# Performance work log

Measured on AMD Instinct MI355X. Metric: run time of the kernel, lower is better.

Reference implementation:

```python
import math
import jax, jax.numpy as jnp
from jax import lax
import numpy as np

D_MODEL = 1024
BATCH = 8
SEQ = 8192
DEPTH = 2

GRID_W = 64
CTX_LEN = 256
N_BRANCH = 3
BRANCH_W = 1024
Q_BLOCK = 128
EPS = 1e-6
ROPE_BASE = 10000.0
NEG_INF = -1e30

MLA_HEADS = 8
MLA_NOPE = 64
MLA_ROPE = 32
MLA_V = 128
MLA_Q_RANK = 384
MLA_KV_RANK = 256

DIFF_HEADS = 8
DIFF_HD = 64
DIFF_V = 2 * DIFF_HD

SWA_HEADS = 16
SWA_KV_HEADS = 4
SWA_GROUP = SWA_HEADS // SWA_KV_HEADS
SWA_HD = 64
WINDOW = 128

IN_SPLITS = (MLA_Q_RANK, MLA_KV_RANK, MLA_ROPE,
             DIFF_HEADS * 2 * DIFF_HD, DIFF_HEADS * 2 * DIFF_HD, DIFF_HEADS * DIFF_V,
             SWA_HEADS * SWA_HD, SWA_KV_HEADS * SWA_HD, SWA_KV_HEADS * SWA_HD,
             N_BRANCH * BRANCH_W, N_BRANCH * D_MODEL)
D_IN = sum(IN_SPLITS)


def rms_norm(x, g):
    xf = x.astype(jnp.float32)
    y = xf * lax.rsqrt(jnp.mean(xf * xf, axis=-1, keepdims=True) + EPS)
    return (y * g.astype(jnp.float32)).astype(x.dtype)


def split_cols(p):
    idx = np.cumsum(np.array(IN_SPLITS))[:-1].tolist()
    return jnp.split(p, idx, axis=-1)


def axial_rope_tables(row, col, rot_dim):
    n_freq = rot_dim // 4
    inv_freq = ROPE_BASE ** (-jnp.arange(n_freq, dtype=jnp.float32) / n_freq)
    ang = jnp.concatenate([row.astype(jnp.float32)[:, None] * inv_freq,
                           col.astype(jnp.float32)[:, None] * inv_freq], axis=-1)
    return jnp.cos(ang), jnp.sin(ang)


def apply_rope(x, cos, sin):
    half = x.shape[-1] // 2
    x1, x2 = x[..., :half], x[..., half:]
    cs = cos[:, None, :].astype(x.dtype)
    sn = sin[:, None, :].astype(x.dtype)
    return jnp.concatenate([x1 * cs - x2 * sn, x2 * cs + x1 * sn], axis=-1)


def sweep_query_blocks(fn, *qs):
    b, n = qs[0].shape[:2]
    nb = n // Q_BLOCK
    blocked = tuple(jnp.moveaxis(q.reshape(b, nb, Q_BLOCK, *q.shape[2:]), 1, 0) for q in qs)
    out = lax.map(lambda args: fn(*args), (jnp.arange(nb),) + blocked)
    out = jnp.moveaxis(out, 0, 1)
    return out.reshape(b, n, *out.shape[3:])


def dense_attend(q, k, v):
    s = jnp.einsum('bqhd,bkhd->bhqk', q * (q.shape[-1] ** -0.5), k)
    p = jax.nn.softmax(s.astype(jnp.float32), axis=-1).astype(v.dtype)
    return jnp.einsum('bhqk,bkhd->bqhd', p, v)


def diff_attend(q, k, v, lam):
    s = jnp.einsum('bqhmd,bkhmd->bhmqk', q * (DIFF_HD ** -0.5), k)
    p = jax.nn.softmax(s.astype(jnp.float32), axis=-1)
    a = (p[:, :, 0] - lam * p[:, :, 1]).astype(v.dtype)
    return jnp.einsum('bhqk,bkhd->bqhd', a, v)


def diff_post(o, subln, lam_init):
    b, n = o.shape[:2]
    return (rms_norm(o, subln) * (1.0 - lam_init)).reshape(b, n, DIFF_HEADS * DIFF_V)


def sink_softmax(sink, parts):
    b, h, g, q = parts[0].shape[:4]
    sk = jnp.broadcast_to(sink.astype(jnp.float32).reshape(1, h, g, 1, 1), (b, h, g, q, 1))
    p = jax.nn.softmax(jnp.concatenate([sk] + [s.astype(jnp.float32) for s in parts], axis=-1), axis=-1)
    out, off = [], 1
    for s in parts:
        out.append(p[..., off:off + s.shape[-1]])
        off += s.shape[-1]
    return out


def mla_heads(qc, kvc, kr, q_norm, w_uq, kv_norm, w_ukv, rope):
    b, n = qc.shape[:2]
    q = (rms_norm(qc, q_norm) @ w_uq).reshape(b, n, MLA_HEADS, MLA_NOPE + MLA_ROPE)
    kv = (rms_norm(kvc, kv_norm) @ w_ukv).reshape(b, n, MLA_HEADS, MLA_NOPE + MLA_V)
    q_nope, q_rot = q[..., :MLA_NOPE], q[..., MLA_NOPE:]
    k_nope, v = kv[..., :MLA_NOPE], kv[..., MLA_NOPE:]
    k_rot = kr[:, :, None, :]
    if rope is not None:
        q_rot = apply_rope(q_rot, *rope)
        k_rot = apply_rope(k_rot, *rope)
    k_rot = jnp.broadcast_to(k_rot, (b, n, MLA_HEADS, MLA_ROPE))
    return (jnp.concatenate([q_nope, q_rot], axis=-1), jnp.concatenate([k_nope, k_rot], axis=-1), v)


def diff_heads(q, k, v, rope):
    b, n = q.shape[:2]
    q = q.reshape(b, n, 2 * DIFF_HEADS, DIFF_HD)
    k = k.reshape(b, n, 2 * DIFF_HEADS, DIFF_HD)
    if rope is not None:
        q = apply_rope(q, *rope)
        k = apply_rope(k, *rope)
    return (q.reshape(b, n, DIFF_HEADS, 2, DIFF_HD), k.reshape(b, n, DIFF_HEADS, 2, DIFF_HD),
            v.reshape(b, n, DIFF_HEADS, DIFF_V))


def swa_heads(q, k, v, rope):
    b, n = q.shape[:2]
    q = q.reshape(b, n, SWA_HEADS, SWA_HD)
    k = k.reshape(b, n, SWA_KV_HEADS, SWA_HD)
    v = v.reshape(b, n, SWA_KV_HEADS, SWA_HD)
    if rope is not None:
        q = apply_rope(q, *rope)
        k = apply_rope(k, *rope)
    return q, k, v


def swa_latent(q, k, v, k_ctx, v_ctx, sink):
    b, n_seq = q.shape[:2]
    span = Q_BLOCK + 2 * WINDOW
    pad = ((0, 0), (WINDOW, WINDOW), (0, 0), (0, 0))
    kp, vp = jnp.pad(k, pad), jnp.pad(v, pad)

    def block(i, qb):
        start = i * Q_BLOCK
        kb = lax.dynamic_slice_in_dim(kp, start, span, axis=1)
        vb = lax.dynamic_slice_in_dim(vp, start, span, axis=1)
        qpos = start + jnp.arange(Q_BLOCK)
        kpos = start - WINDOW + jnp.arange(span)
        mask = (jnp.abs(qpos[:, None] - kpos[None, :]) <= WINDOW) & (kpos >= 0)[None, :] & (kpos < n_seq)[None, :]
        qg = qb.reshape(b, Q_BLOCK, SWA_KV_HEADS, SWA_GROUP, SWA_HD) * (SWA_HD ** -0.5)
        s_loc = jnp.where(mask, jnp.einsum('bqhgd,bkhd->bhgqk', qg, kb).astype(jnp.float32), NEG_INF)
        s_ctx = jnp.einsum('bqhgd,bkhd->bhgqk', qg, k_ctx)
        p_ctx, p_loc = sink_softmax(sink, (s_ctx, s_loc))
        o = (jnp.einsum('bhgqk,bkhd->bqhgd', p_ctx.astype(v.dtype), v_ctx)
             + jnp.einsum('bhgqk,bkhd->bqhgd', p_loc.astype(v.dtype), vb))
        return o.reshape(b, Q_BLOCK, SWA_HEADS * SWA_HD)

    return sweep_query_blocks(block, q)


def swa_context(q, k, v, sink):
    b, n = q.shape[:2]
    qg = q.reshape(b, n, SWA_KV_HEADS, SWA_GROUP, SWA_HD) * (SWA_HD ** -0.5)
    (p,) = sink_softmax(sink, (jnp.einsum('bqhgd,bkhd->bhgqk', qg, k),))
    o = jnp.einsum('bhgqk,bkhd->bqhgd', p.astype(v.dtype), v)
    return o.reshape(b, n, SWA_HEADS * SWA_HD)


def merge_branches(ys, z, gm, w_branch, w_out):
    terms = []
    for r, y in enumerate(ys):
        zr = z[..., r * BRANCH_W:(r + 1) * BRANCH_W]
        gr = gm[..., r * D_MODEL:(r + 1) * D_MODEL]
        terms.append(jax.nn.sigmoid(gr) * ((y * jax.nn.silu(zr)) @ w_branch[r]))
    return (terms[0] + terms[1] + terms[2]) @ w_out


def hybrid_layer(x, ctx, mod_lat, mod_ctx, rope_mla, rope_hd, norm_g, w_in,
                 mla_q_norm, mla_w_uq, mla_kv_norm, mla_w_ukv,
                 lam, lam_init, diff_subln, swa_sink, w_branch, w_out, need_ctx):
    shift, scale, gate = jnp.split(mod_lat[:, None, :], 3, axis=-1)
    shift_c, scale_c, gate_c = jnp.split(mod_ctx, 3, axis=-1)
    h_lat = rms_norm(x, norm_g) * (1.0 + scale) + shift
    h_ctx = rms_norm(ctx, norm_g) * (1.0 + scale_c) + shift_c
    qc_l, kvc_l, kr_l, dq_l, dk_l, dv_l, sq_l, sk_l, sv_l, z_l, gm_l = split_cols(h_lat @ w_in)
    qc_c, kvc_c, kr_c, dq_c, dk_c, dv_c, sq_c, sk_c, sv_c, z_c, gm_c = split_cols(h_ctx @ w_in)

    mq_l, mk_l, mv_l = mla_heads(qc_l, kvc_l, kr_l, mla_q_norm, mla_w_uq, mla_kv_norm, mla_w_ukv, rope_mla)
    mq_c, mk_c, mv_c = mla_heads(qc_c, kvc_c, kr_c, mla_q_norm, mla_w_uq, mla_kv_norm, mla_w_ukv, None)
    mk_all = jnp.concatenate([mk_c, mk_l], axis=1)
    mv_all = jnp.concatenate([mv_c, mv_l], axis=1)
    b, n = x.shape[:2]
    ya_l = sweep_query_blocks(lambda i, qb: dense_attend(qb, mk_all, mv_all), mq_l).reshape(b, n, BRANCH_W)

    dq_l, dk_l, dv_l = diff_heads(dq_l, dk_l, dv_l, rope_hd)
    dq_c, dk_c, dv_c = diff_heads(dq_c, dk_c, dv_c, None)
    dk_all = jnp.concatenate([dk_c, dk_l], axis=1)
    dv_all = jnp.concatenate([dv_c, dv_l], axis=1)
    yb_l = diff_post(sweep_query_blocks(lambda i, qb: diff_attend(qb, dk_all, dv_all, lam), dq_l),
                     diff_subln, lam_init)

    sq_l, sk_l, sv_l = swa_heads(sq_l, sk_l, sv_l, rope_hd)
    sq_c, sk_c, sv_c = swa_heads(sq_c, sk_c, sv_c, None)
    yc_l = swa_latent(sq_l, sk_l, sv_l, sk_c, sv_c, swa_sink)

    x = x + gate * merge_branches((ya_l, yb_l, yc_l), z_l, gm_l, w_branch, w_out)

    if need_ctx:
        bc, nc = ctx.shape[:2]
        ya_c = dense_attend(mq_c, mk_c, mv_c).reshape(bc, nc, BRANCH_W)
        yb_c = diff_post(diff_attend(dq_c, dk_c, dv_c, lam), diff_subln, lam_init)
        yc_c = swa_context(sq_c, sk_c, sv_c, swa_sink)
        ctx = ctx + gate_c * merge_branches((ya_c, yb_c, yc_c), z_c, gm_c, w_branch, w_out)
    return x, ctx


def setup_inputs(seed: int = 0) -> dict:
    key = jax.random.key(seed)
    ks = jax.random.split(key, 22)
    f32 = jnp.float32

    def nrm(k, shape, s):
        return jax.random.normal(k, shape, f32) * s

    L = DEPTH
    return {
        'x': nrm(ks[0], (BATCH, SEQ, D_MODEL), 1.0),
        'c': nrm(ks[1], (BATCH, D_MODEL), 1.0),
        'ctx': nrm(ks[2], (BATCH, CTX_LEN, D_MODEL), 1.0),
        'c_ctx': nrm(ks[3], (D_MODEL,), 1.0),
        'w_mod': nrm(ks[4], (L, D_MODEL, 3 * D_MODEL), D_MODEL ** -0.5),
        'b_mod': nrm(ks[5], (L, 3 * D_MODEL), 0.01),
        'norm_g': 1.0 + nrm(ks[6], (L, D_MODEL), 0.02),
        'w_in': nrm(ks[7], (L, D_MODEL, D_IN), D_MODEL ** -0.5),
        'mla_q_norm': 1.0 + nrm(ks[8], (L, MLA_Q_RANK), 0.02),
        'mla_w_uq': nrm(ks[9], (L, MLA_Q_RANK, MLA_HEADS * (MLA_NOPE + MLA_ROPE)), MLA_Q_RANK ** -0.5),
        'mla_kv_norm': 1.0 + nrm(ks[10], (L, MLA_KV_RANK), 0.02),
        'mla_w_ukv': nrm(ks[11], (L, MLA_KV_RANK, MLA_HEADS * (MLA_NOPE + MLA_V)), MLA_KV_RANK ** -0.5),
        'diff_lq1': nrm(ks[12], (L, DIFF_HD), 0.1),
        'diff_lk1': nrm(ks[13], (L, DIFF_HD), 0.1),
        'diff_lq2': nrm(ks[14], (L, DIFF_HD), 0.1),
        'diff_lk2': nrm(ks[15], (L, DIFF_HD), 0.1),
        'diff_subln': 1.0 + nrm(ks[16], (L, DIFF_V), 0.02),
        'swa_sink': nrm(ks[17], (L, SWA_HEADS), 0.5),
        'w_branch': nrm(ks[18], (L, N_BRANCH, BRANCH_W, D_MODEL), BRANCH_W ** -0.5),
        'w_out': nrm(ks[19], (L, D_MODEL, D_MODEL), D_MODEL ** -0.5),
        'final_norm': 1.0 + nrm(ks[20], (D_MODEL,), 0.02),
    }


def reference(x, c, ctx, c_ctx, w_mod, b_mod, norm_g, w_in, mla_q_norm, mla_w_uq, mla_kv_norm, mla_w_ukv,
              diff_lq1, diff_lk1, diff_lq2, diff_lk2, diff_subln, swa_sink, w_branch, w_out, final_norm):
    n_lat = x.shape[1]
    ROWS = n_lat // GRID_W
# ... rest of the reference not shown
```

## Files before the change

### kernel.hip

```cpp
#define AT_PV8 1
#define AT_NOSBAR 1
#define AT_PV8 1
#define AT_NOSBAR 1
#include <hip/hip_runtime.h>
#include <hip/hip_cooperative_groups.h>
#include <cstdio>
#include <cstdint>
namespace cg = cooperative_groups;

#define DI __device__ __forceinline__
#define LAS __attribute__((address_space(3)))
__device__ __forceinline__ int tid_l() { int t = threadIdx.x; asm volatile("" : "+v"(t)); return t; }
__device__ __forceinline__ int bid_l() { int b = blockIdx.x; asm volatile("" : "+s"(b)); return b; }
__device__ __forceinline__ int lnd(int x) { asm volatile("" : "+s"(x)); return x; }
__device__ __forceinline__ int grd_l() { int g = gridDim.x; asm volatile("" : "+s"(g)); return g; }
typedef unsigned short bf16_t;
typedef short bf16x8 __attribute__((ext_vector_type(8)));
typedef short s16x4 __attribute__((ext_vector_type(4)));
typedef float f32x4 __attribute__((ext_vector_type(4)));
typedef float f32x16 __attribute__((ext_vector_type(16)));
typedef unsigned u32x4 __attribute__((ext_vector_type(4)));
typedef unsigned u32x2 __attribute__((ext_vector_type(2)));

constexpr int DM = 1024, NBATCH = 8, SEQ = 8192, CTX = 256, RB = CTX + SEQ;
constexpr int GB = 2, NGRP = NBATCH / GB, R = GB * RB;
constexpr int NP = 11520;
constexpr int C_QC = 0, C_KVC = 384, C_KR = 640, C_DQ = 768, C_DK = 1792, C_DV = 2816, C_SQ = 3840, C_SK = 4864, C_SV = 5120, C_Z = 5376, C_GM = 8448;
constexpr int D_IN = 11424;
constexpr float EPS = 1e-6f, LOG2E = 1.4426950408889634f;
constexpr float QS64 = 0.125f * LOG2E, QS96 = 0.10206207261596575f * LOG2E;
constexpr float NEGBIG = -1e30f, THR = 8.0f;

constexpr size_t al256(size_t x) { return (x + 255) & ~(size_t)255; }
constexpr size_t WS_WIN = 1u << 20;
constexpr size_t WS_WUQ = al256(WS_WIN + (size_t)2 * NP * 1024 * 2);
constexpr size_t WS_WUKV = al256(WS_WUQ + (size_t)2 * 768 * 384 * 2);
constexpr size_t WS_WB = al256(WS_WUKV + (size_t)2 * 1536 * 256 * 2);
constexpr size_t WS_WO3 = al256(WS_WB + (size_t)2 * 3 * 1024 * 1024 * 2);
constexpr size_t WS_COSH = al256(WS_WO3 + (size_t)2 * 1024 * 3072 * 2);
constexpr size_t WS_SINH = al256(WS_COSH + (size_t)SEQ * 32 * 4);
constexpr size_t WS_COSM = al256(WS_SINH + (size_t)SEQ * 32 * 4);
constexpr size_t WS_SINM = al256(WS_COSM + (size_t)SEQ * 16 * 4);
constexpr size_t WS_MODP = al256(WS_SINM + (size_t)SEQ * 16 * 4);
constexpr size_t WS_MOD = al256(WS_MODP + (size_t)16 * 2 * 9 * 3072 * 4);
constexpr size_t WS_CTX = al256(WS_MOD + (size_t)2 * 9 * 3072 * 4);
constexpr size_t WS_H = al256(WS_CTX + (size_t)NBATCH * CTX * DM * 4);
constexpr size_t WS_P = al256(WS_H + (size_t)R * DM * 2);
constexpr size_t WS_AQ = al256(WS_P + (size_t)R * NP * 2);
constexpr size_t WS_AKV = al256(WS_AQ + (size_t)R * 384 * 2);
constexpr size_t WS_QM = al256(WS_AKV + (size_t)R * 256 * 2);
constexpr size_t WS_KM = al256(WS_QM + (size_t)R * 768 * 2);
constexpr size_t WS_VM = al256(WS_KM + (size_t)R * 768 * 2);
constexpr size_t WS_OD = al256(WS_VM + (size_t)R * 1024 * 2);
constexpr size_t WS_END = al256(WS_OD + (size_t)R * 2048 * 4);
static_assert(WS_END <= ((size_t)1 << 30), "workspace map exceeds 1 GiB");

constexpr int LDS_BYTES = 155648;

DI unsigned pk2(float lo, float hi) { typedef float f2_t __attribute__((ext_vector_type(2))); typedef __bf16 b2_t __attribute__((ext_vector_type(2)));
    f2_t v = {lo, hi}; b2_t b = __builtin_convertvector(v, b2_t); return __builtin_bit_cast(unsigned, b); }
DI u32x4 pack8(f32x4 a, f32x4 b) { u32x4 w; w.x = pk2(a[0], a[1]); w.y = pk2(a[2], a[3]); w.z = pk2(b[0], b[1]); w.w = pk2(b[2], b[3]); return w; }
DI float bflo(unsigned w) { return __uint_as_float(w << 16); }
DI float bfhi(unsigned w) { return __uint_as_float(w & 0xffff0000u); }
DI float wave_sum(float v) {
#pragma unroll
    for (int o = 1; o < 64; o <<= 1) v += __shfl_xor(v, o);
    return v; }
DI float silu_f(float z) { return z / (1.0f + __expf(-z)); }
DI float sigm_f(float z) { return 1.0f / (1.0f + __expf(-z)); }
DI void rope8(f32x4& v0, f32x4& v1, const f32x4 cs, const f32x4 sn) {
    float a, b;
    a = v0[0]; b = v0[1]; v0[0] = a * cs[0] - b * sn[0]; v0[1] = b * cs[0] + a * sn[0];
    a = v0[2]; b = v0[3]; v0[2] = a * cs[1] - b * sn[1]; v0[3] = b * cs[1] + a * sn[1];
    a = v1[0]; b = v1[1]; v1[0] = a * cs[2] - b * sn[2]; v1[1] = b * cs[2] + a * sn[2];
    a = v1[2]; b = v1[3]; v1[2] = a * cs[3] - b * sn[3]; v1[3] = b * cs[3] + a * sn[3];
}
namespace pg8 {
#define PG8_LAS __attribute__((address_space(3)))
typedef unsigned short bf16_t;
typedef short bf16x8 __attribute__((ext_vector_type(8)));
typedef float f32x4 __attribute__((ext_vector_type(4)));
typedef unsigned u32x4 __attribute__((ext_vector_type(4)));
constexpr int BM = 256, BK = 64, HALF = 128, HTB = HALF * BK * 2  , STAGE_BYTES = 8 * HTB, NXCD = 8, WGM = 8;

__host__ __device__ __forceinline__ int lds_byte(int r, int c) { const int st = (r >> 4) * 2 + (c >> 5), rr = r & 15, cc = c & 31, ob = rr * 64 + cc * 2; return st * 1024 + (ob ^ (((ob >> 9) & 1) << 5)); }
__host__ __device__ __forceinline__ void stage_rc(int b, int& R, int& C) { const int st = b / 1024, sb = b % 1024, swz = sb ^ (((sb >> 9) & 1) << 5); R = (st >> 1) * 16 + swz / 64; C = (st & 1) * 32 + (swz % 64) / 2; }
__host__ __device__ __forceinline__ int perm32(int rho) { const int n = rho >> 4, i = rho & 15; return 8 * (i >> 2) + 4 * n + (i & 3); }

struct Unit { int pm, pn; };
struct Gemm { int K, lda, ldb; };
struct Order {
    int nM, nN, nwg, G, c; const char* A; const char* B; unsigned tA, tB; int pnblk; unsigned ablk;
    __device__ __forceinline__ void init(int M, int N, int G_, int c_, const void* A_, int lda, const void* B_, int ldb, int pnblk_, unsigned ablk_) {
        nM = M / BM; nN = N / BM; nwg = nM * nN; G = G_; c = c_; A = (const char*)A_; B = (const char*)B_; tA = (unsigned)(BM * lda * 2); tB = (unsigned)(BM * ldb * 2); pnblk = pnblk_; ablk = ablk_; }
    __device__ __forceinline__ bool next(int i, Unit& u) const {
        const long L = (long)i * G + c; if (L >= nwg) return false;
        int wgid = (int)L; { const int q = nwg / NXCD, r = nwg % NXCD, xcd = wgid % NXCD, off = wgid / NXCD; wgid = (xcd < r ? xcd * (q + 1) : r * (q + 1) + (xcd - r) * q) + off; }
        const int nig = WGM * nN, gid = wgid / nig, fm = gid * WGM, gsz = (nM - fm) < WGM ? (nM - fm) : WGM;
        u.pm = fm + ((wgid % nig) % gsz); u.pn = (wgid % nig) / gsz; return true;
    }
    __device__ __forceinline__ const char* a_base(const Unit& u) const { return A + (size_t)u.pm * tA + (size_t)(u.pn / pnblk) * ablk; }
    __device__ __forceinline__ const char* b_base(const Unit& u) const { return B + (size_t)u.pn * tB; }
};

template <class Epi, class Sched, bool ALIGN_EPI = false, bool SP2 = false>
__device__ __forceinline__ void gemm_phase(PG8_LAS unsigned char* lds, const Gemm g, const Sched& S, const Epi& E) {
    const int tid = tid_l(), wid = __builtin_amdgcn_readfirstlane(tid >> 6), lane = tid & 63, wr = wid >> 2, wc = wid & 3, fr = lane & 15, fq = lane >> 4;
    const int K = g.K, nt = K / BK;
    unsigned voffA[2], voffB[2];
#pragma unroll
    for (int i = 0; i < 2; ++i) { int R, C; stage_rc(tid * 16 + i * 8192, R, C); const int Rb = Epi::PERM ? ((R & ~31) + perm32(R & 31)) : R;
        voffA[i] = (unsigned)(R * g.lda + C) * 2u; voffB[i] = (unsigned)(Rb * g.ldb + C) * 2u; }
    const size_t kstep = (size_t)(BK * 2);
    const size_t hstepA = (size_t)HALF * g.lda * 2, hstepB = (size_t)HALF * g.ldb * 2;
    const unsigned ldsw = (unsigned)wid * 1024u;
    const int aoff = lds_byte(wr * 64 + fr, fq * 8), boff = lds_byte(wc * 32 + fr, fq * 8);
#define PG8_SA(b, h) (((b) * 2 + (h)) * HTB)
#define PG8_SB(b, h) ((4 + (b) * 2 + (h)) * HTB)
#define PG8_STAGE(bufoff, gbase, voff) do { _Pragma("unroll") for (int _i = 0; _i < 2; ++_i) \
        __builtin_amdgcn_global_load_lds((const unsigned*)((const char*)(gbase) + (voff)[_i]), (PG8_LAS unsigned*)(lds + (bufoff) + ldsw + _i * 8192), 16, 0, 0); } while (0)
#define PG8_LDA(dst, b, h) do { _Pragma("unroll") for (int m = 0; m < 4; ++m) _Pragma("unroll") for (int k = 0; k < 2; ++k) dst[m][k] = *(const PG8_LAS bf16x8*)(lds + PG8_SA(b, h) + aoff + m * 2048 + k * 1024); } while (0)
#define PG8_LDB(dst, b, h) do { _Pragma("unroll") for (int n = 0; n < 2; ++n) _Pragma("unroll") for (int k = 0; k < 2; ++k) dst[n][k] = *(const PG8_LAS bf16x8*)(lds + PG8_SB(b, h) + boff + n * 2048 + k * 1024); } while (0)
#define PG8_MMA(ai, bj, At, Bt) do { __builtin_amdgcn_s_setprio(1); _Pragma("unroll") for (int m = 0; m < 4; ++m) _Pragma("unroll") for (int n = 0; n < 2; ++n) _Pragma("unroll") for (int k = 0; k < 2; ++k) \
        acc[ai][bj][m][n] = __builtin_amdgcn_mfma_f32_16x16x32_bf16(Bt[n][k], At[m][k], acc[ai][bj][m][n], 0, 0, 0); __builtin_amdgcn_s_setprio(0); } while (0)
#define PG8_WAIT_V(n) asm volatile("s_waitcnt vmcnt(" #n ")" ::: "memory")
#define PG8_WAIT_L(n) asm volatile("s_waitcnt lgkmcnt(" #n ")" ::: "memory")
#define PG8_BAR __builtin_amdgcn_s_barrier()
#define PG8_SCHED __builtin_amdgcn_sched_barrier(0)
    Unit cur, nxt; int ui = 0;
    if (!S.next(0, cur)) return;
    f32x4 acc[2][2][4][2];
#pragma unroll
    for (int a = 0; a < 2; ++a)
#pragma unroll
        for (int b = 0; b < 2; ++b)
#pragma unroll
            for (int m = 0; m < 4; ++m)
#pragma unroll
                for (int n = 0; n < 2; ++n) acc[a][b][m][n] = (f32x4){0.f, 0.f, 0.f, 0.f};
    bf16x8 At[4][2], B0[2][2], B1[2][2];
    const char* cA = S.a_base(cur); const char* cB = S.b_base(cur);

    if constexpr (SP2) {
        PG8_STAGE(PG8_SB(0, 0), cB, voffB); PG8_STAGE(PG8_SB(0, 1), cB + hstepB, voffB); PG8_STAGE(PG8_SA(0, 0), cA, voffA); PG8_STAGE(PG8_SA(0, 1), cA + hstepA, voffA);
        if (wr == 1) PG8_BAR;
        PG8_WAIT_V(2); PG8_BAR;
        PG8_STAGE(PG8_SB(1, 0), cB + kstep, voffB); PG8_STAGE(PG8_SA(1, 0), cA + kstep, voffA); PG8_STAGE(PG8_SB(1, 1), cB + hstepB + kstep, voffB);
        PG8_WAIT_V(6); PG8_BAR;
    } else {
        PG8_STAGE(PG8_SB(0, 0), cB, voffB); PG8_STAGE(PG8_SA(0, 0), cA, voffA); PG8_STAGE(PG8_SB(0, 1), cB + hstepB, voffB); PG8_STAGE(PG8_SA(0, 1), cA + hstepA, voffA);
        if (wr == 1) PG8_BAR;
        PG8_WAIT_V(4); PG8_BAR;
        PG8_STAGE(PG8_SB(1, 0), cB + kstep, voffB); PG8_STAGE(PG8_SA(1, 0), cA + kstep, voffA); PG8_STAGE(PG8_SB(1, 1), cB + hstepB + kstep, voffB);
        PG8_WAIT_V(6); PG8_BAR;
    }
    for (;;) {
        const bool has_next = S.next(ui + 1, nxt);
        const char* nA = has_next ? S.a_base(nxt) : cA; const char* nB = has_next ? S.b_base(nxt) : cB;
#pragma nounroll
        for (int t = 0; t < nt; t += 2) {
            const bool last = (t == nt - 2);
            const char* a1 = cA + (size_t)(t + 1) * kstep;
            const char* a2 = last ? nA : cA + (size_t)(t + 2) * kstep; const char* b2 = last ? nB : cB + (size_t)(t + 2) * kstep;
            const char* a3 = a2 + kstep; const char* b3 = b2 + kstep;

            if constexpr (SP2) {
            PG8_LDB(B0, 0, 0); PG8_LDB(B1, 0, 1); PG8_SCHED; PG8_LDA(At, 0, 0); PG8_STAGE(PG8_SA(1, 1), a1 + hstepA, voffA);
            PG8_WAIT_V(8); PG8_WAIT_L(0); PG8_BAR; PG8_MMA(0, 0, At, B0); PG8_MMA(0, 1, At, B1); PG8_BAR; PG8_SCHED;
            PG8_LDA(At, 0, 1); PG8_STAGE(PG8_SB(0, 0), b2, voffB); PG8_STAGE(PG8_SB(0, 1), b2 + hstepB, voffB); PG8_STAGE(PG8_SA(0, 0), a2, voffA);
            PG8_WAIT_V(8); PG8_WAIT_L(0); PG8_BAR; PG8_MMA(1, 0, At, B0); PG8_MMA(1, 1, At, B1); PG8_BAR; PG8_SCHED;
            PG8_LDB(B0, 1, 0); PG8_LDB(B1, 1, 1); PG8_SCHED; PG8_LDA(At, 1, 0); PG8_STAGE(PG8_SA(0, 1), a2 + hstepA, voffA);
            PG8_WAIT_V(8); PG8_WAIT_L(0); PG8_BAR; PG8_MMA(0, 0, At, B0); PG8_MMA(0, 1, At, B1); PG8_BAR; PG8_SCHED;
            PG8_LDA(At, 1, 1); PG8_STAGE(PG8_SB(1, 0), b3, voffB); PG8_STAGE(PG8_SB(1, 1), b3 + hstepB, voffB); PG8_STAGE(PG8_SA(1, 0), a3, voffA);
            PG8_WAIT_V(8); PG8_WAIT_L(0); PG8_BAR; PG8_MMA(1, 0, At, B0); PG8_MMA(1, 1, At, B1); PG8_BAR; PG8_SCHED;
            } else {
            PG8_LDB(B0, 0, 0); PG8_SCHED; PG8_LDA(At, 0, 0); PG8_STAGE(PG8_SA(1, 1), a1 + hstepA, voffA);
            PG8_WAIT_L(8); PG8_BAR; PG8_WAIT_L(0); PG8_MMA(0, 0, At, B0); PG8_BAR; PG8_SCHED;
            PG8_LDB(B1, 0, 1); PG8_STAGE(PG8_SB(0, 0), b2, voffB);
            PG8_BAR; PG8_WAIT_L(0); PG8_MMA(0, 1, At, B1); PG8_BAR;
            PG8_LDA(At, 0, 1); PG8_STAGE(PG8_SA(0, 0), a2, voffA);
            PG8_BAR; PG8_WAIT_L(0); PG8_MMA(1, 0, At, B0); PG8_BAR; PG8_SCHED;
            PG8_STAGE(PG8_SB(0, 1), b2 + hstepB, voffB);
// ... 425 lines not shown
        float sv[9];
#pragma unroll
        for (int v = 0; v < 8; ++v) sv[v] = silu_f(ap->in[I_C][v * 1024 + k]);
        sv[8] = silu_f(ap->in[I_CCTX][k]);
        float acc[9];
#pragma unroll
        for (int v = 0; v < 9; ++v) acc[v] = 0.f;
        const float* w = ap->in[I_WMOD] + ((size_t)l * 1024 + kc * 64) * 3072 + nb * 64 + lane;
#pragma unroll 8
        for (int kk = 0; kk < 64; ++kk) { const float wv = w[(size_t)kk * 3072];
#pragma unroll
            for (int v = 0; v < 9; ++v) acc[v] += __uint_as_float(__builtin_amdgcn_readlane(__float_as_uint(sv[v]), kk)) * wv; }
        float* mp = (float*)(ws + WS_MODP) + ((size_t)(l * 16 + kc) * 9) * 3072 + nb * 64 + lane;
#pragma unroll
        for (int v = 0; v < 9; ++v) mp[(size_t)v * 3072] = acc[v];
    }
}
DI void mod_finalize(ArgsP ap) {
    const int tid = tid_l();
    const int gt = bid_l() * 512 + tid, NGT = grd_l() * 512;
    const float* mp = (const float*)(ap->ws + WS_MODP); float* mod = (float*)(ap->ws + WS_MOD);
    for (int i = gt; i < 2 * 9 * 3072; i += NGT) {
        const int l = i / (9 * 3072), rem = i % (9 * 3072), n = rem % 3072;
        float s = ap->in[I_BMOD][l * 3072 + n];
#pragma unroll
        for (int kc = 0; kc < 16; ++kc) s += mp[(size_t)(l * 16 + kc) * 9 * 3072 + rem];
        mod[i] = s;
    }
}
DI void ph_norm_mod(ArgsP ap, int l, int g) {
    const int tid = tid_l(), lane = tid & 63, wid = __builtin_amdgcn_readfirstlane(tid >> 6);
    const int gw = bid_l() * 8 + wid, NGW = grd_l() * 8;
    const float* ng = ap->in[I_NORMG] + l * 1024; const float* mod = (const float*)(ap->ws + WS_MOD) + (size_t)l * 9 * 3072;
    const float* xs = (l == 0) ? ap->in[I_X] : ap->out; const float* cs = (l == 0) ? ap->in[I_CTX] : (const float*)(ap->ws + WS_CTX);
    bf16_t* H = (bf16_t*)(ap->ws + WS_H);
    for (int r = gw; r < R; r += NGW) {
        const int bl = r / RB, j = r % RB, b = g * GB + bl;
        const float* src; const float* md;
        if (j < CTX) { src = cs + ((size_t)b * CTX + j) * DM; md = mod + 8 * 3072; } else { src = xs + ((size_t)b * SEQ + (j - CTX)) * DM; md = mod + (size_t)b * 3072; }
        f32x4 v[4]; float ss = 0.f;
#pragma unroll
        for (int q = 0; q < 4; ++q) { v[q] = *(const f32x4*)(src + 4 * (lane + 64 * q)); ss += (v[q][0] * v[q][0] + v[q][1] * v[q][1]) + (v[q][2] * v[q][2] + v[q][3] * v[q][3]); }
        const float rstd = 1.0f / sqrtf(wave_sum(ss) * (1.0f / DM) + EPS);
#pragma unroll
        for (int q = 0; q < 4; ++q) { const int idx = 4 * (lane + 64 * q);
            const f32x4 gg = *(const f32x4*)(ng + idx), sh = *(const f32x4*)(md + idx), sc = *(const f32x4*)(md + 1024 + idx);
            const f32x4 y = (v[q] * rstd * gg) * (sc + 1.0f) + sh;
            u32x2 w; w.x = pk2(y[0], y[1]); w.y = pk2(y[2], y[3]); *(u32x2*)(H + (size_t)r * DM + idx) = w; }
    }
}
DI void ph_mla_norm(ArgsP ap) {
    const int tid = tid_l(), lane = tid & 63, wid = __builtin_amdgcn_readfirstlane(tid >> 6);
    const int gw = bid_l() * 8 + wid, NGW = grd_l() * 8;
    const bf16_t* P = (const bf16_t*)(ap->ws + WS_P); bf16_t* AQ = (bf16_t*)(ap->ws + WS_AQ); bf16_t* AKV = (bf16_t*)(ap->ws + WS_AKV); bf16_t* KM = (bf16_t*)(ap->ws + WS_KM);
    for (int r = gw; r < R; r += NGW) {
        const bf16_t* row = P + (size_t)r * NP;
        const u32x4 c0 = *(const u32x4*)(row + 8 * lane);
        u32x4 c1 = {0u, 0u, 0u, 0u}; if (lane < 20) c1 = *(const u32x4*)(row + 8 * (64 + lane));
        float f0[8] = {bflo(c0.x), bfhi(c0.x), bflo(c0.y), bfhi(c0.y), bflo(c0.z), bfhi(c0.z), bflo(c0.w), bfhi(c0.w)};
        float f1[8] = {bflo(c1.x), bfhi(c1.x), bflo(c1.y), bfhi(c1.y), bflo(c1.z), bfhi(c1.z), bflo(c1.w), bfhi(c1.w)};
        float s0 = 0.f, s1 = 0.f;
#pragma unroll
        for (int i = 0; i < 8; ++i) { s0 += f0[i] * f0[i]; s1 += f1[i] * f1[i]; }
        const float sq = wave_sum(lane < 48 ? s0 : 0.f);
        const float skv = wave_sum((lane >= 48 ? s0 : 0.f) + (lane < 16 ? s1 : 0.f));
        const float rq = 1.0f / sqrtf(sq * (1.0f / 384.0f) + EPS), rkv = 1.0f / sqrtf(skv * (1.0f / 256.0f) + EPS);
        { const float rr = lane < 48 ? rq : rkv; u32x4 w; w.x = pk2(f0[0] * rr, f0[1] * rr); w.y = pk2(f0[2] * rr, f0[3] * rr); w.z = pk2(f0[4] * rr, f0[5] * rr); w.w = pk2(f0[6] * rr, f0[7] * rr);
          if (lane < 48) *(u32x4*)(AQ + (size_t)r * 384 + 8 * lane) = w; else *(u32x4*)(AKV + (size_t)r * 256 + 8 * (lane - 48)) = w; }
        if (lane < 16) { u32x4 w; w.x = pk2(f1[0] * rkv, f1[1] * rkv); w.y = pk2(f1[2] * rkv, f1[3] * rkv); w.z = pk2(f1[4] * rkv, f1[5] * rkv); w.w = pk2(f1[6] * rkv, f1[7] * rkv);
            *(u32x4*)(AKV + (size_t)r * 256 + 8 * (16 + lane)) = w; }
        else if (lane < 20) {
#pragma unroll
            for (int h = 0; h < 8; ++h) *(u32x4*)(KM + (size_t)r * 768 + h * 96 + 64 + 8 * (lane - 16)) = c1; }
    }
}
DI void ph_diff_post(ArgsP ap, int l) {
    const int tid = tid_l(), lane = tid & 63, wid = __builtin_amdgcn_readfirstlane(tid >> 6);
    const int gw = bid_l() * 8 + wid, NGW = grd_l() * 8;
    const float lam_init = (l == 0) ? 0.2f : (0.8f - 0.6f * 0.7408182206817179f);
    const float d1 = wave_sum(ap->in[I_LQ1][l * 64 + lane] * ap->in[I_LK1][l * 64 + lane]), d2 = wave_sum(ap->in[I_LQ2][l * 64 + lane] * ap->in[I_LK2][l * 64 + lane]);
    const float lam = expf(d1) - expf(d2) + lam_init;
    const float sl0 = ap->in[I_SUBLN][l * 128 + 2 * lane] * (1.0f - lam_init), sl1 = ap->in[I_SUBLN][l * 128 + 2 * lane + 1] * (1.0f - lam_init);
    const float* OD = (const float*)(ap->ws + WS_OD); bf16_t* P = (bf16_t*)(ap->ws + WS_P);
    for (int it = gw; it < R * 8; it += NGW) {
        const int r = it >> 3, h = it & 7;
        if (l != 0 && (r % RB) < CTX) continue;
        const float* o1 = OD + (size_t)r * 2048 + (2 * h) * 128 + 2 * lane; const float* o2 = o1 + 128;
        const float a0 = o1[0] - lam * o2[0], a1 = o1[1] - lam * o2[1];
        const float rstd = 1.0f / sqrtf(wave_sum(a0 * a0 + a1 * a1) * (1.0f / 128.0f) + EPS);
        unsigned* zp = (unsigned*)(P + (size_t)r * NP + C_Z + 1024 + h * 128 + 2 * lane); const unsigned z = *zp;
        *zp = pk2(a0 * rstd * sl0 * silu_f(bflo(z)), a1 * rstd * sl1 * silu_f(bfhi(z)));
    }
}
DI void ph_final_norm(ArgsP ap) {
    const int tid = tid_l(), lane = tid & 63, wid = __builtin_amdgcn_readfirstlane(tid >> 6);
    const int gw = bid_l() * 8 + wid, NGW = grd_l() * 8; const float* fg = ap->in[I_FNORM];
    for (int r = gw; r < NBATCH * SEQ; r += NGW) {
        float* row = ap->out + (size_t)r * DM; f32x4 v[4]; float ss = 0.f;
#pragma unroll
        for (int q = 0; q < 4; ++q) { v[q] = *(const f32x4*)(row + 4 * (lane + 64 * q)); ss += (v[q][0] * v[q][0] + v[q][1] * v[q][1]) + (v[q][2] * v[q][2] + v[q][3] * v[q][3]); }
        const float rstd = 1.0f / sqrtf(wave_sum(ss) * (1.0f / DM) + EPS);
#pragma unroll
        for (int q = 0; q < 4; ++q) { const int idx = 4 * (lane + 64 * q); *(f32x4*)(row + idx) = v[q] * rstd * *(const f32x4*)(fg + idx); }
    }
}
template <bool DRY>
DI void ph_attention(ArgsP ap, int l, LAS unsigned char* lds) {
    constexpr int OM0 = DRY ? 2 : 0;
    const int G = grd_l(), bx = bid_l(), vcu = (G % 8 == 0) ? (bx % 8) * (G / 8) + bx / 8 : bx;
    bf16_t* P = (bf16_t*)(ap->ws + WS_P); const bf16_t* QM = (const bf16_t*)(ap->ws + WS_QM); const bf16_t* KM = (const bf16_t*)(ap->ws + WS_KM); const bf16_t* VM = (const bf16_t*)(ap->ws + WS_VM);
    float* OD = (float*)(ap->ws + WS_OD); const float* sink = ap->in[I_SINK] + l * 16;
#if !defined(ATT_ONLY) || ATT_ONLY == 1
    for (int u = vcu; u < GB * 8 * 32; u += G) { const int bh = u >> 5, qb = u & 31, bl = bh >> 3, h = bh & 7; const size_t rb = (size_t)bl * RB, q0 = rb + CTX + 256 * qb;
        attn_unit<96, 128, OM0, false>(lds, QM + q0 * 768 + h * 96, 768, KM + rb * 768 + h * 96, 768, VM + rb * 1024 + h * 128, 1024, RB / 64, 0, 0, 0, 0, NEGBIG, 0.f, P + q0 * NP + C_Z + h * 128, NP, OD, 0); }
#endif
#if !defined(ATT_ONLY) || ATT_ONLY == 2
    for (int u = vcu; u < GB * 16 * 32; u += G) { const int bh = u >> 5, qb = u & 31, bl = bh >> 4, hm = bh & 15; const size_t rb = (size_t)bl * RB, q0 = rb + CTX + 256 * qb;
        attn_unit<64, 128, 1, false>(lds, P + q0 * NP + C_DQ + hm * 64, NP, P + rb * NP + C_DK + hm * 64, NP, P + rb * NP + C_DV + (hm >> 1) * 128, NP, RB / 64, 0, 0, 0, 0, NEGBIG, 0.f, nullptr, 0, OD + q0 * 2048 + hm * 128, 2048); }
#endif
#if !defined(ATT_ONLY) || ATT_ONLY == 3
    for (int u = vcu; u < GB * 16 * 32; u += G) { const int bh = u >> 5, qb = u & 31, bl = bh >> 4, h = bh & 15; const size_t rb = (size_t)bl * RB, q0 = rb + CTX + 256 * qb;
        const int lo = (256 * qb - 128 < 0) ? 0 : 256 * qb - 128, hi = (256 * qb + 384 > SEQ) ? SEQ : 256 * qb + 384;
        attn_unit<64, 64, OM0, true>(lds, P + q0 * NP + C_SQ + h * 64, NP, P + rb * NP + C_SK + (h >> 2) * 64, NP, P + rb * NP + C_SV + (h >> 2) * 64, NP, CTX / 64, CTX + lo, (hi - lo) / 64, lo, 256 * qb, sink[h] * LOG2E, 1.0f,
                              P + q0 * NP + C_Z + 2048 + h * 64, NP, OD, 0); }
#endif
#if !defined(ATT_ONLY)
    if (l == 0) {
        for (int u = vcu; u < GB * 40; u += G) { const int bl = u / 40, k = u % 40; const size_t rb = (size_t)bl * RB;
            if (k < 8) { const int h = k;
                attn_unit<96, 128, OM0, false>(lds, QM + rb * 768 + h * 96, 768, KM + rb * 768 + h * 96, 768, VM + rb * 1024 + h * 128, 1024, CTX / 64, 0, 0, 0, 0, NEGBIG, 0.f, P + rb * NP + C_Z + h * 128, NP, OD, 0); }
            else if (k < 24) { const int hm = k - 8;
                attn_unit<64, 128, 1, false>(lds, P + rb * NP + C_DQ + hm * 64, NP, P + rb * NP + C_DK + hm * 64, NP, P + rb * NP + C_DV + (hm >> 1) * 128, NP, CTX / 64, 0, 0, 0, 0, NEGBIG, 0.f, nullptr, 0, OD + rb * 2048 + hm * 128, 2048); }
            else { const int h = k - 24;
                attn_unit<64, 64, OM0, false>(lds, P + rb * NP + C_SQ + h * 64, NP, P + rb * NP + C_SK + (h >> 2) * 64, NP, P + rb * NP + C_SV + (h >> 2) * 64, NP, CTX / 64, 0, 0, 0, 0, sink[h] * LOG2E, 1.0f, P + rb * NP + C_Z + 2048 + h * 64, NP, OD, 0); }
        }
    }
#endif
}

__global__ void __launch_bounds__(512, 2) hybrid_fwd(Args a_unused) {
    extern __shared__ __attribute__((aligned(16))) unsigned char lds_raw[];
    LAS unsigned char* lds = (LAS unsigned char*)lds_raw;
    cg::grid_group grid = cg::this_grid();
#ifndef NO_PRO
    prologue(args_ptr(), lds);
#endif
    grid.sync();
    mod_finalize(args_ptr());
    grid.sync();
    for (int l = 0; l < 2; ++l) {
        for (int g = 0; g < NGRP; ++g) {
            ph_norm_mod(args_ptr(), lnd(l), lnd(g));
            grid.sync();
#ifndef NO_GEMM
            {
                unsigned char* ws = args_ptr()->ws; const int G = grd_l(), bx = bid_l();
                pg8::Gemm gm{1024, 1024, 1024}; pg8::Order S; S.init(R, NP, G, bx, ws + WS_H, 1024, (bf16_t*)(ws + WS_WIN) + (size_t)l * NP * 1024, 1024, 1 << 20, 0);
                EpiIn E{ws};
                pg8::gemm_phase<EpiIn, pg8::Order, true, true>(lds, gm, S, E);
#ifdef PROBE_G1
                __syncthreads(); pg8::gemm_phase<EpiIn, pg8::Order, true, true>(lds, gm, S, E);
#endif
            }
#endif
            grid.sync();
            ph_mla_norm(args_ptr());
            grid.sync();
#ifndef NO_GEMM2
            {
                unsigned char* ws = args_ptr()->ws; const int G = grd_l(), bx = bid_l();
                pg8::Gemm gq{384, 384, 384}; pg8::Order Sq; Sq.init(R, 768, G, bx, ws + WS_AQ, 384, (bf16_t*)(ws + WS_WUQ) + (size_t)l * 768 * 384, 384, 1 << 20, 0);
                EpiQ Eq{ws};
#ifndef NO_GQ
                pg8::gemm_phase<EpiQ, pg8::Order, true, true>(lds, gq, Sq, Eq);
#endif
            }
            {
                unsigned char* ws = args_ptr()->ws; const int G = grd_l(), bx = bid_l();
                pg8::Gemm gk{256, 256, 256}; pg8::Order Sk; Sk.init(R, 1536, G, bx, ws + WS_AKV, 256, (bf16_t*)(ws + WS_WUKV) + (size_t)l * 1536 * 256, 256, 1 << 20, 0);
                EpiKV Ek{ws};
#ifndef NO_GK
                pg8::gemm_phase<EpiKV, pg8::Order, true, true>(lds, gk, Sk, Ek);
#endif
            }
#endif
            grid.sync();
#ifndef NO_ATT
#ifdef PROBE_ATT
            ph_attention<true>(args_ptr(), lnd(l), lds);
            grid.sync();
#endif
            ph_attention<false>(args_ptr(), lnd(l), lds);
#endif
            grid.sync();
            ph_diff_post(args_ptr(), lnd(l));
            grid.sync();
#ifndef NO_BR
            {
                unsigned char* ws = args_ptr()->ws; const int G = grd_l(), bx = bid_l();
                pg8::Gemm gb{1024, NP, 1024}; pg8::Order S; S.init(R, 3072, G, bx, (bf16_t*)(ws + WS_P) + C_Z, NP, (bf16_t*)(ws + WS_WB) + (size_t)l * 3 * 1024 * 1024, 1024, 4, 1024 * 2);
                EpiBr E{ws};
                pg8::gemm_phase<EpiBr, pg8::Order, true, true>(lds, gb, S, E);
            }
#endif
            grid.sync();
#ifndef NO_OUT
            {
                ArgsP ap = args_ptr(); unsigned char* ws = ap->ws; const int G = grd_l(), bx = bid_l();
                pg8::Gemm go{3072, NP, 3072}; pg8::Order S; S.init(R, 1024, G, bx, (bf16_t*)(ws + WS_P) + C_GM, NP, (bf16_t*)(ws + WS_WO3) + (size_t)l * 1024 * 3072, 3072, 1 << 20, 0);
                EpiOut E{l, g, (l == 0) ? ap->in[I_X] : (const float*)ap->out, ap->out, ap->in[I_CTX], ws};
                pg8::gemm_phase<EpiOut, pg8::Order, true, true>(lds, go, S, E);
            }
#endif
        }
        grid.sync();
    }
    ph_final_norm(args_ptr());
}

extern "C" void kernel_launch(void* const* d_in, const int* in_sizes, int n_in, void* d_out, int out_size, void* d_ws, size_t ws_size, hipStream_t stream) {
    static int grid = 0;
    if (grid == 0) {
        if (n_in != 21 || ws_size < WS_END) { fprintf(stderr, "kernel_launch: expected 21 inputs and >= %zu bytes of workspace (got %d, %zu)\n", (size_t)WS_END, n_in, ws_size); grid = -1; return; }
        int dev = 0, cus = 0, per_cu = 0;
        (void)hipGetDevice(&dev); (void)hipDeviceGetAttribute(&cus, hipDeviceAttributeMultiprocessorCount, dev);
        if (hipFuncSetAttribute((const void*)hybrid_fwd, hipFuncAttributeMaxDynamicSharedMemorySize, LDS_BYTES) != hipSuccess) fprintf(stderr, "kernel_launch: hipFuncSetAttribute failed\n");
        if (hipOccupancyMaxActiveBlocksPerMultiprocessor(&per_cu, (const void*)hybrid_fwd, 512, LDS_BYTES) != hipSuccess || per_cu < 1) { per_cu = 1; (void)hipGetLastError(); }
        if (cus <= 0) cus = 256;
        grid = cus * per_cu;
    }
    if (grid < 0) return;
    Args a{};
    for (int i = 0; i < 21; ++i) a.in[i] = (const float*)d_in[i];
    a.out = (float*)d_out; a.ws = (unsigned char*)d_ws;
    void* args[] = {&a};
    hipError_t e = hipLaunchCooperativeKernel((const void*)hybrid_fwd, dim3(grid), dim3(512), args, LDS_BYTES, stream);
    if (e != hipSuccess) fprintf(stderr, "kernel_launch: cooperative launch failed: %s (grid %d)\n", hipGetErrorString(e), grid);
}
```

Before: 21.97 ms.

## Use hierarchical XCD grid barrier, skip context rows in last-layer GEMMs, vectorize diff post

Replaces most cooperative grid.sync calls with a custom two-level barrier: blocks first count arrivals per XCD, then one leader per XCD synchronizes at the top level. It also lets the branch and output GEMMs skip the context-token M-tiles in layer 1, where context rows are no longer needed. The diff-attention post-processing now handles one row per wave across all 8 heads, with batched loads. The custom barrier depends on zeroed workspace words (a memset is added to every launch) and on a timeout fallback, so a hang or race is possible if the arrival assumptions fail.

Result: faster. 20.18 ms (-8.1%).

```diff
diff --git a/kernel.hip b/kernel.hip
--- a/kernel.hip
+++ b/kernel.hip
@@ -55,7 +55,7 @@
 constexpr size_t WS_END = al256(WS_OD + (size_t)R * 2048 * 4);
 static_assert(WS_END <= ((size_t)1 << 30), "workspace map exceeds 1 GiB");
 
-constexpr int LDS_BYTES = 155648;
+constexpr int LDS_BYTES = 155648, XB_LDS_OFF = 155136;
 
 DI unsigned pk2(float lo, float hi) { typedef float f2_t __attribute__((ext_vector_type(2))); typedef __bf16 b2_t __attribute__((ext_vector_type(2)));
     f2_t v = {lo, hi}; b2_t b = __builtin_convertvector(v, b2_t); return __builtin_bit_cast(unsigned, b); }
@@ -90,14 +90,15 @@
 struct Unit { int pm, pn; };
 struct Gemm { int K, lda, ldb; };
 struct Order {
-    int nM, nN, nwg, G, c; const char* A; const char* B; unsigned tA, tB; int pnblk; unsigned ablk;
-    __device__ __forceinline__ void init(int M, int N, int G_, int c_, const void* A_, int lda, const void* B_, int ldb, int pnblk_, unsigned ablk_) {
-        nM = M / BM; nN = N / BM; nwg = nM * nN; G = G_; c = c_; A = (const char*)A_; B = (const char*)B_; tA = (unsigned)(BM * lda * 2); tB = (unsigned)(BM * ldb * 2); pnblk = pnblk_; ablk = ablk_; }
+    int nM, nN, nwg, G, c; const char* A; const char* B; unsigned tA, tB; int pnblk; unsigned ablk; int skipctx;
+    __device__ __forceinline__ void init(int M, int N, int G_, int c_, const void* A_, int lda, const void* B_, int ldb, int pnblk_, unsigned ablk_, int skipctx_ = 0) {
+        skipctx = skipctx_; nM = M / BM; if (skipctx) nM -= nM / 33;
+        nN = N / BM; nwg = nM * nN; G = G_; c = c_; A = (const char*)A_; B = (const char*)B_; tA = (unsigned)(BM * lda * 2); tB = (unsigned)(BM * ldb * 2); pnblk = pnblk_; ablk = ablk_; }
     __device__ __forceinline__ bool next(int i, Unit& u) const {
         const long L = (long)i * G + c; if (L >= nwg) return false;
         int wgid = (int)L; { const int q = nwg / NXCD, r = nwg % NXCD, xcd = wgid % NXCD, off = wgid / NXCD; wgid = (xcd < r ? xcd * (q + 1) : r * (q + 1) + (xcd - r) * q) + off; }
         const int nig = WGM * nN, gid = wgid / nig, fm = gid * WGM, gsz = (nM - fm) < WGM ? (nM - fm) : WGM;
-        u.pm = fm + ((wgid % nig) % gsz); u.pn = (wgid % nig) / gsz; return true;
+        u.pm = fm + ((wgid % nig) % gsz); u.pn = (wgid % nig) / gsz; if (skipctx) u.pm += u.pm / 32 + 1; return true;
     }
     __device__ __forceinline__ const char* a_base(const Unit& u) const { return A + (size_t)u.pm * tA + (size_t)(u.pn / pnblk) * ablk; }
     __device__ __forceinline__ const char* b_base(const Unit& u) const { return B + (size_t)u.pn * tB; }
@@ -689,14 +690,19 @@
     const float lam = expf(d1) - expf(d2) + lam_init;
     const float sl0 = ap->in[I_SUBLN][l * 128 + 2 * lane] * (1.0f - lam_init), sl1 = ap->in[I_SUBLN][l * 128 + 2 * lane + 1] * (1.0f - lam_init);
     const float* OD = (const float*)(ap->ws + WS_OD); bf16_t* P = (bf16_t*)(ap->ws + WS_P);
-    for (int it = gw; it < R * 8; it += NGW) {
-        const int r = it >> 3, h = it & 7;
+    typedef float f32x2 __attribute__((ext_vector_type(2)));
+    for (int r = gw; r < R; r += NGW) {
         if (l != 0 && (r % RB) < CTX) continue;
-        const float* o1 = OD + (size_t)r * 2048 + (2 * h) * 128 + 2 * lane; const float* o2 = o1 + 128;
-        const float a0 = o1[0] - lam * o2[0], a1 = o1[1] - lam * o2[1];
-        const float rstd = 1.0f / sqrtf(wave_sum(a0 * a0 + a1 * a1) * (1.0f / 128.0f) + EPS);
-        unsigned* zp = (unsigned*)(P + (size_t)r * NP + C_Z + 1024 + h * 128 + 2 * lane); const unsigned z = *zp;
-        *zp = pk2(a0 * rstd * sl0 * silu_f(bflo(z)), a1 * rstd * sl1 * silu_f(bfhi(z)));
+        const float* ob = OD + (size_t)r * 2048 + 2 * lane; unsigned* zb = (unsigned*)(P + (size_t)r * NP + C_Z + 1024 + 2 * lane);
+        f32x2 o1[8], o2[8]; unsigned z[8];
+#pragma unroll
+        for (int h = 0; h < 8; ++h) { o1[h] = *(const f32x2*)(ob + (2 * h) * 128); o2[h] = *(const f32x2*)(ob + (2 * h + 1) * 128); z[h] = zb[h * 64]; }
+#pragma unroll
+        for (int h = 0; h < 8; ++h) {
+            const float a0 = o1[h][0] - lam * o2[h][0], a1 = o1[h][1] - lam * o2[h][1];
+            const float rstd = 1.0f / sqrtf(wave_sum(a0 * a0 + a1 * a1) * (1.0f / 128.0f) + EPS);
+            zb[h * 64] = pk2(a0 * rstd * sl0 * silu_f(bflo(z[h])), a1 * rstd * sl1 * silu_f(bfhi(z[h])));
+        }
     }
 }
 DI void ph_final_norm(ArgsP ap) {
@@ -745,20 +751,95 @@
 #endif
 }
 
+#define RLX_AGENT __ATOMIC_RELAXED, __HIP_MEMORY_SCOPE_AGENT
+#define XB_TMO      128
+#define XB_XCNT(j)  (256  + 64 * (j))
+#define XB_XSUB(j)  (1280 + 64 * (j))
+#define XB_XGEN(j)  (2304 + 64 * (j))
+#define XB_TOP      3328
+#define XB_TOPGEN   3392
+#define XCD_BAR_WORDS 3456
+#define XB_SPIN_CAP (1u << 18)
+
+__device__ __forceinline__ unsigned xb_ld(unsigned* p)              { return __hip_atomic_load(p, __ATOMIC_RELAXED, __HIP_MEMORY_SCOPE_AGENT); }
+__device__ __forceinline__ unsigned xb_add(unsigned* p, unsigned v) { return __hip_atomic_fetch_add(p, v, __ATOMIC_RELAXED, __HIP_MEMORY_SCOPE_AGENT); }
+__device__ __forceinline__ unsigned xb_xcc_id() { return (unsigned)__builtin_amdgcn_s_getreg((3 << 11) | 20) & 0xFu; }
+#define XB_SPIN(cond, bar) do { unsigned _sp = 0; while (cond) { __builtin_amdgcn_s_sleep(1); \
+    if ((++_sp & 255u) == 0u) { if (xb_ld(&(bar)[XB_TMO])) break; if (_sp > XB_SPIN_CAP) { atomicAdd(&(bar)[XB_TMO], 1u); break; } } } } while (0)
+
+struct XcdBarrier {
+    unsigned* bar; unsigned x;
+    volatile LAS unsigned* st;
+};
+
+__device__ __forceinline__ XcdBarrier xcd_barrier_post(unsigned* bar, volatile LAS unsigned* st) {
+    XcdBarrier b; b.bar = bar; b.x = xb_xcc_id(); b.st = st;
+    if (threadIdx.x == 0) (void)xb_add(&bar[XB_XCNT(b.x)], 1u);
+    return b;
+}
+__device__ __forceinline__ void xcd_barrier_complete(unsigned* bar, unsigned x, unsigned& nloc, unsigned& nx) {
+    const unsigned G = gridDim.x * gridDim.y * gridDim.z;
+    unsigned sum, cnt, mine, sp = 0u;
+    for (;;) {
+        sum = 0u; cnt = 0u; mine = 0u;
+#pragma unroll
+        for (unsigned j = 0; j < 16; ++j) { const unsigned c = xb_ld(&bar[XB_XCNT(j)]); sum += c; cnt += (c > 0u) ? 1u : 0u; mine = (j == x) ? c : mine; }
+        if (sum == G) break;
+        __builtin_amdgcn_s_sleep(1);
+        if ((++sp & 255u) == 0u) { if (xb_ld(&bar[XB_TMO])) break; if (sp > XB_SPIN_CAP) { atomicAdd(&bar[XB_TMO], 1u); break; } }
+    }
+    nloc = mine > 0u ? mine : 1u; nx = cnt > 0u ? cnt : 1u;
+}
+
+__device__ __forceinline__ void xcd_barrier(const XcdBarrier& b) {
+    asm volatile("s_waitcnt vmcnt(0)" ::: "memory");
+    __syncthreads();
+    if (threadIdx.x == 0) {
+        unsigned* bar = b.bar;
+        __builtin_amdgcn_s_waitcnt(0);
+        unsigned nloc = b.st[0], nx = b.st[1];
+        if (nloc == 0u) { xcd_barrier_complete(bar, b.x, nloc, nx); b.st[0] = nloc; b.st[1] = nx; }
+        const unsigned old = xb_add(&bar[XB_XSUB(b.x)], 1u);
+        const unsigned gen = old / nloc;
+        if (old + 1u == (gen + 1u) * nloc) {
+            __builtin_amdgcn_fence(__ATOMIC_RELEASE, "agent");
+            asm volatile("s_waitcnt vmcnt(0)" ::: "memory");
+            const unsigned og = xb_add(&bar[XB_TOP], 1u);
+            const unsigned tg = og / nx;
+            if (og + 1u == (tg + 1u) * nx) xb_add(&bar[XB_TOPGEN], 1u);
+            else XB_SPIN(xb_ld(&bar[XB_TOPGEN]) == tg, bar);
+            __builtin_amdgcn_fence(__ATOMIC_ACQUIRE, "agent");
+            xb_add(&bar[XB_XGEN(b.x)], 1u);
+            asm volatile("s_waitcnt vmcnt(0)" ::: "memory");
+        } else {
+            XB_SPIN(xb_ld(&bar[XB_XGEN(b.x)]) == gen, bar);
+            __builtin_amdgcn_fence(__ATOMIC_ACQUIRE, "agent");
+            asm volatile("s_waitcnt vmcnt(0)" ::: "memory");
+        }
+    }
+    __syncthreads();
+}
+
+
 __global__ void __launch_bounds__(512, 2) hybrid_fwd(Args a_unused) {
     extern __shared__ __attribute__((aligned(16))) unsigned char lds_raw[];
     LAS unsigned char* lds = (LAS unsigned char*)lds_raw;
     cg::grid_group grid = cg::this_grid();
+    { volatile LAS unsigned* xst = (volatile LAS unsigned*)(lds + XB_LDS_OFF);
+      if (threadIdx.x < 2) xst[threadIdx.x] = 0u;
+      __syncthreads();
+      (void)xcd_barrier_post((unsigned*)(args_ptr()->ws), xst); }
+#define GSYNC() do { XcdBarrier b_; b_.bar = (unsigned*)(args_ptr()->ws); b_.x = xb_xcc_id(); b_.st = (volatile LAS unsigned*)(lds + XB_LDS_OFF); xcd_barrier(b_); } while (0)
 #ifndef NO_PRO
     prologue(args_ptr(), lds);
 #endif
     grid.sync();
     mod_finalize(args_ptr());
-    grid.sync();
+    GSYNC();
     for (int l = 0; l < 2; ++l) {
         for (int g = 0; g < NGRP; ++g) {
             ph_norm_mod(args_ptr(), lnd(l), lnd(g));
-            grid.sync();
+            GSYNC();
 #ifndef NO_GEMM
             {
                 unsigned char* ws = args_ptr()->ws; const int G = grd_l(), bx = bid_l();
@@ -770,9 +851,9 @@
 #endif
             }
 #endif
-            grid.sync();
+            GSYNC();
             ph_mla_norm(args_ptr());
-            grid.sync();
+            GSYNC();
 #ifndef NO_GEMM2
             {
                 unsigned char* ws = args_ptr()->ws; const int G = grd_l(), bx = bid_l();
@@ -791,36 +872,36 @@
 #endif
             }
 #endif
-            grid.sync();
+            GSYNC();
 #ifndef NO_ATT
 #ifdef PROBE_ATT
             ph_attention<true>(args_ptr(), lnd(l), lds);
-            grid.sync();
+            GSYNC();
 #endif
             ph_attention<false>(args_ptr(), lnd(l), lds);
 #endif
-            grid.sync();
+            GSYNC();
             ph_diff_post(args_ptr(), lnd(l));
-            grid.sync();
+            GSYNC();
 #ifndef NO_BR
             {
                 unsigned char* ws = args_ptr()->ws; const int G = grd_l(), bx = bid_l();
-                pg8::Gemm gb{1024, NP, 1024}; pg8::Order S; S.init(R, 3072, G, bx, (bf16_t*)(ws + WS_P) + C_Z, NP, (bf16_t*)(ws + WS_WB) + (size_t)l * 3 * 1024 * 1024, 1024, 4, 1024 * 2);
+                pg8::Gemm gb{1024, NP, 1024}; pg8::Order S; S.init(R, 3072, G, bx, (bf16_t*)(ws + WS_P) + C_Z, NP, (bf16_t*)(ws + WS_WB) + (size_t)l * 3 * 1024 * 1024, 1024, 4, 1024 * 2, l != 0);
                 EpiBr E{ws};
                 pg8::gemm_phase<EpiBr, pg8::Order, true, true>(lds, gb, S, E);
             }
 #endif
-            grid.sync();
+            GSYNC();
 #ifndef NO_OUT
             {
                 ArgsP ap = args_ptr(); unsigned char* ws = ap->ws; const int G = grd_l(), bx = bid_l();
-                pg8::Gemm go{3072, NP, 3072}; pg8::Order S; S.init(R, 1024, G, bx, (bf16_t*)(ws + WS_P) + C_GM, NP, (bf16_t*)(ws + WS_WO3) + (size_t)l * 1024 * 3072, 3072, 1 << 20, 0);
+                pg8::Gemm go{3072, NP, 3072}; pg8::Order S; S.init(R, 1024, G, bx, (bf16_t*)(ws + WS_P) + C_GM, NP, (bf16_t*)(ws + WS_WO3) + (size_t)l * 1024 * 3072, 3072, 1 << 20, 0, l != 0);
                 EpiOut E{l, g, (l == 0) ? ap->in[I_X] : (const float*)ap->out, ap->out, ap->in[I_CTX], ws};
                 pg8::gemm_phase<EpiOut, pg8::Order, true, true>(lds, go, S, E);
             }
 #endif
         }
-        grid.sync();
+        GSYNC();
     }
     ph_final_norm(args_ptr());
 }
@@ -840,6 +921,7 @@
     Args a{};
     for (int i = 0; i < 21; ++i) a.in[i] = (const float*)d_in[i];
     a.out = (float*)d_out; a.ws = (unsigned char*)d_ws;
+    (void)hipMemsetAsync(d_ws, 0, 16384, stream);
     void* args[] = {&a};
     hipError_t e = hipLaunchCooperativeKernel((const void*)hybrid_fwd, dim3(grid), dim3(512), args, LDS_BYTES, stream);
     if (e != hipSuccess) fprintf(stderr, "kernel_launch: cooperative launch failed: %s (grid %d)\n", hipGetErrorString(e), grid);
```
